# Optimization experiments

Measured on AMD Instinct MI355X. Metric: run time of the kernel, lower is better.

## Reference

```python
import math
import jax
import jax.numpy as jnp
from jax import lax
import numpy as np

D_MODEL = 2048
BATCH = 4
SEQ = 2048
DEPTH = 2

HEAD_DIM = 128
N_HEADS = D_MODEL // HEAD_DIM
GLA_HEADS = N_HEADS // 4
DIFF_HEADS = (N_HEADS - GLA_HEADS) // 2
MOBA_HEADS = N_HEADS - GLA_HEADS - DIFF_HEADS
DIFF_QK_DIM = HEAD_DIM // 2
DIFF_Q_BLOCK = 128
GLA_DK = HEAD_DIM // 2
GLA_DV = HEAD_DIM
GLA_GATE_RANK = 16
GLA_TAU = 16.0
GLA_CHUNK = 64
MOBA_BLOCK = 256
MOBA_TOPK = 3
MOBA_Q_CHUNK = 32
ROPE_THETA = 10000.0
D_FF = ((8 * D_MODEL // 3 + 255) // 256) * 256
PLE_DIM = 256
LN_EPS = 1e-5
DEEPNORM_ALPHA = (2 * DEPTH) ** 0.25
DEEPNORM_BETA = (8 * DEPTH) ** -0.25

_IN_WIDTHS = (
    DIFF_HEADS * 2 * DIFF_QK_DIM,
    DIFF_HEADS * 2 * DIFF_QK_DIM,
    DIFF_HEADS * HEAD_DIM,
    GLA_HEADS * GLA_DK,
    GLA_HEADS * GLA_DK,
    GLA_HEADS * GLA_DV,
    GLA_HEADS * GLA_DV,
    GLA_GATE_RANK,
    MOBA_HEADS * HEAD_DIM,
    MOBA_HEADS * HEAD_DIM,
    MOBA_HEADS * HEAD_DIM,
)
D_IN = int(sum(_IN_WIDTHS))
IN_SPLITS = tuple(int(v) for v in np.cumsum(_IN_WIDTHS)[:-1])
MIX_WIDTH = (DIFF_HEADS + GLA_HEADS + MOBA_HEADS) * HEAD_DIM


def layer_norm(x, g, b):
    xf = x.astype(jnp.float32)
    mu = jnp.mean(xf, axis=-1, keepdims=True)
    var = jnp.mean(jnp.square(xf - mu), axis=-1, keepdims=True)
    return ((xf - mu) * lax.rsqrt(var + LN_EPS) * g + b).astype(x.dtype)


def rms_norm(x, g):
    xf = x.astype(jnp.float32)
    return (xf * lax.rsqrt(jnp.mean(xf * xf, axis=-1, keepdims=True) + LN_EPS) * g).astype(x.dtype)


def swiglu(h, w_gate, w_up, w_down):
    return (jax.nn.silu(h @ w_gate) * (h @ w_up)) @ w_down


def to_heads(t, n, d):
    b, s, _ = t.shape
    return t.reshape(b, s, n, d).transpose(0, 2, 1, 3)


def rope(t, positions):
    d = t.shape[-1]
    inv = ROPE_THETA ** (-jnp.arange(0, d, 2, dtype=jnp.float32) / d)
    ang = positions.astype(jnp.float32)[:, None, :, None] * inv
    cos, sin = jnp.cos(ang), jnp.sin(ang)
    tf = t.astype(jnp.float32)
    t1, t2 = tf[..., : d // 2], tf[..., d // 2:]
    return jnp.concatenate([t1 * cos - t2 * sin, t2 * cos + t1 * sin], axis=-1).astype(t.dtype)


def diff_attention(q1, q2, k1, k2, v, lam):
    b, h, s, dqk = q1.shape
    scale = dqk ** -0.5
    key_pos = jnp.arange(s)

    def block(i):
        qs = i * DIFF_Q_BLOCK
        q1b = lax.dynamic_slice_in_dim(q1, qs, DIFF_Q_BLOCK, axis=2)
        q2b = lax.dynamic_slice_in_dim(q2, qs, DIFF_Q_BLOCK, axis=2)
        mask = (qs + jnp.arange(DIFF_Q_BLOCK))[:, None] >= key_pos[None, :]
        s1 = jnp.einsum('bhqd,bhkd->bhqk', q1b, k1).astype(jnp.float32) * scale
        s2 = jnp.einsum('bhqd,bhkd->bhqk', q2b, k2).astype(jnp.float32) * scale
        a1 = jax.nn.softmax(jnp.where(mask, s1, -jnp.inf), axis=-1)
        a2 = jax.nn.softmax(jnp.where(mask, s2, -jnp.inf), axis=-1)
        a = (a1 - lam * a2).astype(v.dtype)
        return jnp.einsum('bhqk,bhkd->bhqd', a, v)

    out = lax.map(block, jnp.arange(s // DIFF_Q_BLOCK))
    return jnp.moveaxis(out, 0, 2).reshape(b, h, s, v.shape[-1])


def gla_chunked(q, k, v, log_a):
    dtype = v.dtype
    q, k, v, log_a = (t.astype(jnp.float32) for t in (q, k, v, log_a))
    b, h, s, dk = q.shape
    dv = v.shape[-1]
    n = s // GLA_CHUNK
    chunk = lambda t: jnp.moveaxis(t.reshape(b, h, n, GLA_CHUNK, t.shape[-1]), 2, 0)
    causal = jnp.tril(jnp.ones((GLA_CHUNK, GLA_CHUNK), dtype=bool))

    def step(state, inp):
        qc, kc, vc, gc = inp
        cum = jnp.cumsum(gc, axis=-2)
        inter = jnp.einsum('bhik,bhkv->bhiv', qc * jnp.exp(cum), state)
        rel = cum[:, :, :, None, :] - cum[:, :, None, :, :]
        decay = jnp.exp(jnp.where(causal[:, :, None], rel, -jnp.inf))
        att = jnp.einsum('bhik,bhjk,bhijk->bhij', qc, kc, decay)
        out = inter + jnp.einsum('bhij,bhjv->bhiv', att, vc)
        last = cum[:, :, -1:, :]
        new_state = jnp.exp(last[:, :, 0, :])[..., None] * state + jnp.einsum(
            'bhjk,bhjv->bhkv', kc * jnp.exp(last - cum), vc)
        return new_state, out

    state0 = jnp.zeros((b, h, dk, dv), jnp.float32)
    _, out = lax.scan(step, state0, (chunk(q), chunk(k), chunk(v), chunk(log_a)))
    return jnp.moveaxis(out, 0, 2).reshape(b, h, s, dv).astype(dtype)


def moba_attention(q, k, v):
    b, h, s, d = q.shape
    scale = d ** -0.5
    nb = -(-s // MOBA_BLOCK)
    pad = nb * MOBA_BLOCK - s
    kp = jnp.pad(k, ((0, 0), (0, 0), (0, pad), (0, 0)))
    vp = jnp.pad(v, ((0, 0), (0, 0), (0, pad), (0, 0)))
    kb = kp.reshape(b, h, nb, MOBA_BLOCK, d)
    vb = vp.reshape(b, h, nb, MOBA_BLOCK, d)
    kmean = jnp.mean(kb.astype(jnp.float32), axis=3)
    kt = min(MOBA_TOPK, nb)
    bi = jnp.arange(b)[:, None, None, None]
    hi = jnp.arange(h)[None, :, None, None]

    def chunk(c):
        qs = c * MOBA_Q_CHUNK
        own = qs // MOBA_BLOCK
        qc = lax.dynamic_slice_in_dim(q, qs, MOBA_Q_CHUNK, axis=2)
        gate = jnp.einsum('bhqd,bhnd->bhqn', qc.astype(jnp.float32), kmean)
        gate = jnp.where(jnp.arange(nb) < own, gate, -jnp.inf)
        _, idx = lax.top_k(gate, kt)
        valid = jnp.repeat(jnp.arange(kt) < own, MOBA_BLOCK)
        ksel = kb[bi, hi, idx]
        vsel = vb[bi, hi, idx]
        s_sel = jnp.einsum('bhqd,bhqrkd->bhqrk', qc, ksel).astype(jnp.float32) * scale
        s_sel = jnp.where(valid, s_sel.reshape(b, h, MOBA_Q_CHUNK, kt * MOBA_BLOCK), -jnp.inf)
        kown = lax.dynamic_slice_in_dim(kp, own * MOBA_BLOCK, MOBA_BLOCK, axis=2)
        vown = lax.dynamic_slice_in_dim(vp, own * MOBA_BLOCK, MOBA_BLOCK, axis=2)
        own_mask = (own * MOBA_BLOCK + jnp.arange(MOBA_BLOCK))[None, :] <= (qs + jnp.arange(MOBA_Q_CHUNK))[:, None]
        s_own = jnp.einsum('bhqd,bhkd->bhqk', qc, kown).astype(jnp.float32) * scale
        s_own = jnp.where(own_mask, s_own, -jnp.inf)
        probs = jax.nn.softmax(jnp.concatenate([s_sel, s_own], axis=-1), axis=-1).astype(v.dtype)
        p_sel = probs[..., : kt * MOBA_BLOCK].reshape(b, h, MOBA_Q_CHUNK, kt, MOBA_BLOCK)
        p_own = probs[..., kt * MOBA_BLOCK:]
        return (jnp.einsum('bhqrk,bhqrkd->bhqd', p_sel, vsel)
                + jnp.einsum('bhqk,bhkd->bhqd', p_own, vown))

    out = lax.map(chunk, jnp.arange(s // MOBA_Q_CHUNK))
    return jnp.moveaxis(out, 0, 2).reshape(b, h, s, d)


def token_mix(h, positions, w_in, w_out, diff_lambda, diff_norm_g, gla_gate_up, gla_gate_b,
              gla_norm_g, layer):
    b, s, _ = h.shape
    proj = h @ w_in
    dq, dk, dv, gq, gk, gv, gr, gg, mq, mk, mv = jnp.split(proj, IN_SPLITS, axis=-1)

    lam_init = 0.8 - 0.6 * math.exp(-0.3 * layer)
    lf = diff_lambda.astype(jnp.float32)
    lam = jnp.exp(jnp.sum(lf[0] * lf[1])) - jnp.exp(jnp.sum(lf[2] * lf[3])) + lam_init
    dq = dq.reshape(b, s, DIFF_HEADS, 2, DIFF_QK_DIM).transpose(0, 2, 3, 1, 4)
    dk = dk.reshape(b, s, DIFF_HEADS, 2, DIFF_QK_DIM).transpose(0, 2, 3, 1, 4)
    q1, q2 = rope(dq[:, :, 0], positions), rope(dq[:, :, 1], positions)
    k1, k2 = rope(dk[:, :, 0], positions), rope(dk[:, :, 1], positions)
    o_diff = diff_attention(q1, q2, k1, k2, to_heads(dv, DIFF_HEADS, HEAD_DIM), lam)
    o_diff = rms_norm(o_diff.transpose(0, 2, 1, 3), diff_norm_g) * (1.0 - lam_init)
    o_diff = o_diff.reshape(b, s, DIFF_HEADS * HEAD_DIM)

    log_a = jax.nn.log_sigmoid(gg @ gla_gate_up + gla_gate_b) / GLA_TAU
    o_gla = gla_chunked(to_heads(gq, GLA_HEADS, GLA_DK) * (GLA_DK ** -0.5),
                        to_heads(gk, GLA_HEADS, GLA_DK),
                        to_heads(gv, GLA_HEADS, GLA_DV),
                        to_heads(log_a, GLA_HEADS, GLA_DK))
    o_gla = rms_norm(o_gla.transpose(0, 2, 1, 3), gla_norm_g).reshape(b, s, GLA_HEADS * GLA_DV)
    o_gla = o_gla * jax.nn.silu(gr)

    o_moba = moba_attention(rope(to_heads(mq, MOBA_HEADS, HEAD_DIM), positions),
                            rope(to_heads(mk, MOBA_HEADS, HEAD_DIM), positions),
                            to_heads(mv, MOBA_HEADS, HEAD_DIM))
    o_moba = o_moba.transpose(0, 2, 1, 3).reshape(b, s, MOBA_HEADS * HEAD_DIM)

    return jnp.concatenate([o_diff, o_gla, o_moba], axis=-1) @ w_out


def setup_inputs(seed: int = 0) -> dict:
    key = jax.random.key(seed)
    ks = jax.random.split(key, 21)
    nrm = lambda k, shape, scale: jax.random.normal(k, shape, jnp.float32) * scale
    beta = DEEPNORM_BETA
    return {
        "x": nrm(ks[0], (BATCH, SEQ, D_MODEL), 1.0),
        "p": nrm(ks[1], (DEPTH, BATCH, SEQ, PLE_DIM), 1.0),
        "positions": jnp.broadcast_to(jnp.arange(SEQ, dtype=jnp.int32)[None, :], (BATCH, SEQ)),
        "w_in": nrm(ks[2], (DEPTH, D_MODEL, D_IN), D_MODEL ** -0.5),
        "w_out": nrm(ks[3], (DEPTH, MIX_WIDTH, D_MODEL), beta * MIX_WIDTH ** -0.5),
        "diff_lambda": nrm(ks[4], (DEPTH, 4, DIFF_QK_DIM), 0.1),
        "diff_norm_g": 1.0 + nrm(ks[5], (DEPTH, HEAD_DIM), 0.02),
        "gla_gate_up": nrm(ks[6], (DEPTH, GLA_GATE_RANK, GLA_HEADS * GLA_DK), GLA_GATE_RANK ** -0.5),
        "gla_gate_b": nrm(ks[7], (DEPTH, GLA_HEADS * GLA_DK), 0.1),
        "gla_norm_g": 1.0 + nrm(ks[8], (DEPTH, GLA_DV), 0.02),
        "ffn1_gate": nrm(ks[9], (DEPTH, D_MODEL, D_FF), D_MODEL ** -0.5),
        "ffn1_up": nrm(ks[10], (DEPTH, D_MODEL, D_FF), D_MODEL ** -0.5),
        "ffn1_down": nrm(ks[11], (DEPTH, D_FF, D_MODEL), beta * D_FF ** -0.5),
        "ffn2_gate": nrm(ks[12], (DEPTH, D_MODEL, D_FF), D_MODEL ** -0.5),
        "ffn2_up": nrm(ks[13], (DEPTH, D_MODEL, D_FF), D_MODEL ** -0.5),
        "ffn2_down": nrm(ks[14], (DEPTH, D_FF, D_MODEL), beta * D_FF ** -0.5),
        "w_pe": nrm(ks[15], (DEPTH, PLE_DIM, D_MODEL), beta * PLE_DIM ** -0.5),
        "w_pg": nrm(ks[16], (DEPTH, D_MODEL, D_MODEL), D_MODEL ** -0.5),
        "ln_g": 1.0 + nrm(ks[17], (DEPTH, 4, D_MODEL), 0.02),
        "ln_b": nrm(ks[18], (DEPTH, 4, D_MODEL), 0.02),
    }


def reference(x, p, positions, w_in, w_out, diff_lambda, diff_norm_g, gla_gate_up, gla_gate_b,
              gla_norm_g, ffn1_gate, ffn1_up, ffn1_down, ffn2_gate, ffn2_up, ffn2_down,
              w_pe, w_pg, ln_g, ln_b):
    a = DEEPNORM_ALPHA
    for i in range(DEPTH):
        x = layer_norm(a * x + 0.5 * swiglu(x, ffn1_gate[i], ffn1_up[i], ffn1_down[i]), ln_g[i, 0], ln_b[i, 0])
# ... rest of the reference not shown
```

## Files before the change

kernel.hip:

```cpp
#include <hip/hip_runtime.h>
#include <hip/hip_cooperative_groups.h>
#include <cstdio>
#include <cstdint>
namespace cg = cooperative_groups;

#define LAS __attribute__((address_space(3)))
typedef unsigned short bf16_t;
typedef short bf16x8 __attribute__((ext_vector_type(8)));
typedef float f32x2 __attribute__((ext_vector_type(2)));
typedef float f32x4 __attribute__((ext_vector_type(4)));
typedef float f32x16 __attribute__((ext_vector_type(16)));
typedef unsigned u32x2 __attribute__((ext_vector_type(2)));
typedef unsigned u32x4 __attribute__((ext_vector_type(4)));

constexpr int NB = 4, SEQ = 2048, DM = 2048, MTOK = NB * SEQ, FF = 5632, DIN = 6160, PLE = 256, DEPTH = 2;
constexpr int PROJW = 4096;
constexpr int C_DQ = 0, C_DK = 768, C_MQ = 1536, C_MK = 2304, C_GQ = 3072, C_GK = 3328, C_GR = 3584;
constexpr int W_DQ = 0, W_DK = 768, W_DV = 1536, W_GQ = 2304, W_GK = 2560, W_GV = 2816, W_GR = 3328, W_GG = 3840, W_MQ = 3856, W_MK = 4624, W_MV = 5392;
constexpr float LN_EPS = 1e-5f;
constexpr float ALPHA = 1.4142135623730951f;
constexpr float LOG2E = 1.4426950408889634f;
constexpr float NEG_BIG = -1.0e30f;

constexpr size_t MiB = 1u << 20;
// ... 363 lines not shown
    { const float* p = a->in[1]; bf16_t* pb = (bf16_t*)(c.ws + WS_PB);
      for (int m = c.gw; m < 2 * MTOK; m += c.NGW) { const f32x4 v = *((const f32x4*)(p + (size_t)m * PLE) + c.lane); u32x2 w; w.x = pk_bf16(v.x, v.y); w.y = pk_bf16(v.z, v.w); *((u32x2*)(pb + (size_t)m * PLE) + c.lane) = w; } }
    { const int* pos = (const int*)a->in[2]; float* r128 = (float*)(c.ws + WS_R128); float* r64 = (float*)(c.ws + WS_R64);
      const int gt = c.gw * 64 + c.lane, NT = c.NGW * 64;
      for (int idx = gt; idx < MTOK * 64; idx += NT) { const int m = idx >> 6, f = idx & 63;
          const float inv = exp2f(-(float)f * (13.287712379549449f / 64.f));
          const float ang = (float)pos[m] * inv;
          const double rev = (double)ang * 0.15915494309189535; const float fr = (float)(rev - rint(rev));
          const float cv = __builtin_amdgcn_cosf(fr), sv = __builtin_amdgcn_sinf(fr);
          r128[2 * idx] = cv; r128[2 * idx + 1] = sv;
          if ((f & 1) == 0) { const int i2 = m * 32 + (f >> 1); r64[2 * i2] = cv; r64[2 * i2 + 1] = sv; } } }
    { const int gt = c.gw * 64 + c.lane, NT = c.NGW * 64;
      for (int idx = gt; idx < 2 * 16 * DM; idx += NT) { const int l = idx / (16 * DM), rr = (idx / DM) & 15, k = idx % DM;
          ((bf16_t*)(c.ws + WS_W + (size_t)l * WL_SIZE + WL_GG))[rr * DM + k] = (bf16_t)(pk_bf16(a->in[3][(size_t)l * DM * DIN + (size_t)k * DIN + W_GG + rr], 0.f) & 0xffffu); } }
}

__device__ __forceinline__ void ln_phase(const Ctx& c, const float* z, float* xo, bf16_t* xbo, const float* g, const float* b) {
    for (int m = c.gw; m < MTOK; m += c.NGW) {
        const f32x4* zr = (const f32x4*)(z + (size_t)m * DM) + c.lane;
        f32x4 v[8]; float s = 0.f;
#pragma unroll
        for (int j = 0; j < 8; ++j) { v[j] = zr[64 * j]; s += (v[j].x + v[j].y) + (v[j].z + v[j].w); }
        const float mean = wave_sum(s) * (1.f / DM); float s2 = 0.f;
#pragma unroll
        for (int j = 0; j < 8; ++j) { v[j] = v[j] - mean; s2 += (v[j].x * v[j].x + v[j].y * v[j].y) + (v[j].z * v[j].z + v[j].w * v[j].w); }
        const float rstd = 1.f / sqrtf(wave_sum(s2) * (1.f / DM) + LN_EPS);
        f32x4* xr = (f32x4*)(xo + (size_t)m * DM) + c.lane;
#pragma unroll
        for (int j = 0; j < 8; ++j) { const f32x4 gv = ((const f32x4*)g)[c.lane + 64 * j], bv = ((const f32x4*)b)[c.lane + 64 * j]; const f32x4 o = v[j] * rstd * gv + bv; xr[64 * j] = o;
            if (xbo) { u32x2 w; w.x = pk_bf16(o.x, o.y); w.y = pk_bf16(o.z, o.w); ((u32x2*)(xbo + (size_t)m * DM) + c.lane)[64 * j] = w; } }
    }
}

__device__ __forceinline__ void gg_phase(const Ctx& c, const bf16_t* xb, const bf16_t* wgg, float* gg) {
    const int row = c.lane & 15, quad = c.lane >> 4;
    for (int t = c.gw; t < MTOK / 16; t += c.NGW) {
        f32x4 acc = {0.f, 0.f, 0.f, 0.f};
        const bf16_t* ap = xb + (size_t)(t * 16 + row) * DM + quad * 8; const bf16_t* bp = wgg + (size_t)row * DM + quad * 8;
#pragma unroll 8
        for (int k0 = 0; k0 < DM; k0 += 32) { const bf16x8 av = *(const bf16x8*)(ap + k0), bv = *(const bf16x8*)(bp + k0); acc = __builtin_amdgcn_mfma_f32_16x16x32_bf16(av, bv, acc, 0, 0, 0); }
#pragma unroll
        for (int j = 0; j < 4; ++j) gg[(size_t)(t * 16 + quad * 4 + j) * 16 + row] = acc[j];
    }
}

__device__ __forceinline__ int perm23(int t) { return (t & ~12) | ((t & 4) << 1) | ((t & 8) >> 1); }
__device__ __forceinline__ void post_phase(const Ctx& c, ArgsP a, int l) {
    const bf16_t* proj = (const bf16_t*)(c.ws + WS_PROJ); const float* gg = (const float*)(c.ws + WS_GG);
    bf16_t* QT = (bf16_t*)(c.ws + WS_QT); bf16_t* KT = (bf16_t*)(c.ws + WS_KT); bf16_t* KTT = (bf16_t*)(c.ws + WS_KTT);
    float* EL = (float*)(c.ws + WS_EL); bf16_t* KM = (bf16_t*)(c.ws + WS_KM);
    const float* gate_up = a->in[7] + (size_t)l * 16 * 256; const float* gate_b = a->in[8] + (size_t)l * 256;
    for (int task = c.gw; task < 512 + 192; task += c.NGW) {
        if (task < 512) {
            const int bh = task >> 5, ch = task & 31, b = bh >> 2, hh = bh & 3, k = c.lane;
            float up[16];
#pragma unroll
            for (int r = 0; r < 16; ++r) up[r] = gate_up[r * 256 + hh * 64 + k];
            const float bias = gate_b[hh * 64 + k];
            float cum = 0.f;
            const int tok0 = b * SEQ + ch * 64; const size_t rb = (size_t)bh * SEQ + ch * 64;
            for (int t8 = 0; t8 < 8; ++t8) {
                unsigned kk[8];
#pragma unroll
                for (int tt = 0; tt < 8; ++tt) { const int t = t8 * 8 + tt; const int tok = tok0 + t;
                    const f32x4* gp = (const f32x4*)(gg + (size_t)tok * 16);
                    float pre = bias;
#pragma unroll
                    for (int q = 0; q < 4; ++q) { const f32x4 gv = gp[q]; pre += gv.x * up[4 * q] + gv.y * up[4 * q + 1] + gv.z * up[4 * q + 2] + gv.w * up[4 * q + 3]; }
                    const float ls = fminf(pre, 0.f) - log1pf(expf(-fabsf(pre)));
                    cum += ls * (1.f / 16.f);
                    const float qv = bf2f(proj[(size_t)tok * PROJW + C_GQ + hh * 64 + k]), kv = bf2f(proj[(size_t)tok * PROJW + C_GK + hh * 64 + k]);
                    const float qt = qv * expf(cum) * 0.125f, kt = kv * expf(-cum);
                    const bf16_t qb = (bf16_t)(pk_bf16(qt, 0.f) & 0xffffu), kb = (bf16_t)(pk_bf16(kt, 0.f) & 0xffffu);
                    QT[(rb + t) * 64 + k] = qb; KT[(rb + t) * 64 + k] = kb; kk[tt] = kb; }
                bf16_t* dst = KTT + ((size_t)(bh * 32 + ch) * 64 + k) * 64 + (t8 >> 2) * 32;
                const int t8l = t8 & 3;
                u32x2 w0, w1; w0.x = kk[0] | (kk[1] << 16); w0.y = kk[2] | (kk[3] << 16); w1.x = kk[4] | (kk[5] << 16); w1.y = kk[6] | (kk[7] << 16);
                *(u32x2*)(dst + (t8l >> 1) * 16 + 0 * 8 + (t8l & 1) * 4) = w0;
                *(u32x2*)(dst + (t8l >> 1) * 16 + 1 * 8 + (t8l & 1) * 4) = w1;
            }
            EL[(size_t)(bh * 32 + ch) * 64 + k] = expf(cum);
            asm volatile("s_waitcnt vmcnt(0)" ::: "memory");
            {
                const int r = c.lane & 31, h = c.lane >> 5;
                const bf16_t* QTb = QT + rb * 64; const bf16_t* KTb = KT + rb * 64; const bf16_t* KTTb = KTT + (size_t)(bh * 32 + ch) * 4096;
                f32x16 x00, x01, x11;
#pragma unroll
                for (int i = 0; i < 16; ++i) { x00[i] = 0.f; x01[i] = 0.f; x11[i] = 0.f; }
#pragma unroll
                for (int ks = 0; ks < 4; ++ks) {
                    const bf16x8 k0 = *(const bf16x8*)(KTb + (size_t)r * 64 + 16 * ks + 8 * h), k1 = *(const bf16x8*)(KTb + (size_t)(32 + r) * 64 + 16 * ks + 8 * h);
                    const bf16x8 q0 = *(const bf16x8*)(QTb + (size_t)r * 64 + 16 * ks + 8 * h), q1 = *(const bf16x8*)(QTb + (size_t)(32 + r) * 64 + 16 * ks + 8 * h);
                    x00 = MFMA32(k0, q0, x00); x01 = MFMA32(k0, q1, x01); x11 = MFMA32(k1, q1, x11);
                }
#pragma unroll
                for (int i = 0; i < 16; ++i) if (crow(i, h) > r) { x00[i] = 0.f; x11[i] = 0.f; }
                const bf16x8 p00a = pack8(x00, 0), p00b = pack8(x00, 1), p01a = pack8(x01, 0), p01b = pack8(x01, 1), p11a = pack8(x11, 0), p11b = pack8(x11, 1);
                bf16x8 ka0[4], ka1[4];
#pragma unroll
                for (int ts = 0; ts < 4; ++ts) { ka0[ts] = *(const bf16x8*)(KTTb + (size_t)r * 64 + 16 * ts + 8 * h); ka1[ts] = *(const bf16x8*)(KTTb + (size_t)(32 + r) * 64 + 16 * ts + 8 * h); }
                float* OI = (float*)(c.ws + WS_OI) + (rb) * 128; float* DST = (float*)(c.ws + WS_DST) + (size_t)(bh * 32 + ch) * 8192;
                const bf16_t* VTb = (const bf16_t*)(c.ws + WS_VT) + (size_t)(768 + hh * 128 + r) * MTOK + (size_t)tok0 + 8 * h;
                for (int sl = 0; sl < 4; ++sl) {
                    bf16x8 vb[4];
#pragma unroll
                    for (int ts = 0; ts < 4; ++ts) vb[ts] = *(const bf16x8*)(VTb + (size_t)(32 * sl) * MTOK + 16 * ts);
                    f32x16 o0, o1, d0, d1;
#pragma unroll
                    for (int i = 0; i < 16; ++i) { o0[i] = 0.f; o1[i] = 0.f; d0[i] = 0.f; d1[i] = 0.f; }
                    o0 = MFMA32(vb[0], p00a, o0); o0 = MFMA32(vb[1], p00b, o0);
                    o1 = MFMA32(vb[0], p01a, o1); o1 = MFMA32(vb[1], p01b, o1); o1 = MFMA32(vb[2], p11a, o1); o1 = MFMA32(vb[3], p11b, o1);
#pragma unroll
                    for (int ts = 0; ts < 4; ++ts) { d0 = MFMA32(vb[ts], ka0[ts], d0); d1 = MFMA32(vb[ts], ka1[ts], d1); }
#pragma unroll
                    for (int q = 0; q < 4; ++q) { f32x4 v0, v1; v0.x = o0[4 * q]; v0.y = o0[4 * q + 1]; v0.z = o0[4 * q + 2]; v0.w = o0[4 * q + 3]; v1.x = o1[4 * q]; v1.y = o1[4 * q + 1]; v1.z = o1[4 * q + 2]; v1.w = o1[4 * q + 3];
                        *(f32x4*)(OI + (size_t)r * 128 + 32 * sl + 8 * q + 4 * h) = v0; *(f32x4*)(OI + (size_t)(32 + r) * 128 + 32 * sl + 8 * q + 4 * h) = v1; }
#pragma unroll
                    for (int i = 0; i < 16; ++i) { DST[(size_t)(32 * sl + crow(i, h)) * 64 + r] = d0[i]; DST[(size_t)(32 * sl + crow(i, h)) * 64 + 32 + r] = d1[i]; }
                }
            }
        } else {
            const int t2 = task - 512, b = t2 / 48, hd = (t2 / 8) % 6, blk = t2 & 7;
            const bf16_t* kp = proj + (size_t)(b * SEQ + blk * 256) * PROJW + C_MK + hd * 128 + 2 * c.lane;
            float s0 = 0.f, s1 = 0.f;
#pragma unroll 8
            for (int t = 0; t < 256; ++t) { const unsigned w = *(const unsigned*)(kp + (size_t)t * PROJW); s0 += bflo(w); s1 += bfhi(w); }
            *(unsigned*)(KM + (size_t)((b * 6 + hd) * 8 + blk) * 128 + 2 * c.lane) = pk_bf16(s0 * (1.f / 256.f), s1 * (1.f / 256.f));
        }
    }
}

template <int DQ, bool QLDS>
__device__ __forceinline__ void attn_pass(const bf16_t* qrow  , const bf16_t* kbase  , const bf16_t* vbase  ,
                                          int qt, int own, unsigned selmask, int r, int h, f32x16 (&O)[4], LAS unsigned char* wlds  ) {
    constexpr int NKS = DQ / 16;
    bf16x8 qf[QLDS ? 1 : NKS];
    if constexpr (QLDS) {
#pragma unroll
        for (int ks = 0; ks < NKS; ++ks) *(LAS bf16x8*)(wlds + ks * 1024) = *(const bf16x8*)(qrow + 16 * ks);
    } else {
#pragma unroll
        for (int ks = 0; ks < NKS; ++ks) qf[ks] = *(const bf16x8*)(qrow + 16 * ks);
    }
#pragma unroll
    for (int t = 0; t < 4; ++t)
#pragma unroll
        for (int i = 0; i < 16; ++i) O[t][i] = 0.f;
    unsigned bmask = 0u;
    for (int n = 0; n < own; ++n) if (__ballot((selmask >> n) & 1u) != 0ull) bmask |= 1u << n;
    bmask |= 0xffffff00u | (0xffu & ~((1u << own) - 1u));
    bmask = (unsigned)__builtin_amdgcn_readfirstlane((int)bmask);
    float m = NEG_BIG, l = 0.f;
    int kt = 8 * __builtin_ctz(bmask);
    bf16x8 kf[NKS];
    { const bf16_t* kp = kbase + (size_t)(kt * 32) * PROJW;
#pragma unroll
      for (int ks = 0; ks < NKS; ++ks) kf[ks] = *(const bf16x8*)(kp + 16 * ks); }
    while (kt <= qt) {
        int nk = kt + 1;
        if ((nk & 7) == 0) { const unsigned rem = bmask >> (nk >> 3); nk += 8 * __builtin_ctz(rem); }
        const int n = kt >> 3;
        const bool vis = (n >= own) || ((selmask >> n) & 1u);
        bf16x8 vf[8];
        const bf16_t* vp = vbase + kt * 32;
#pragma unroll
        for (int t = 0; t < 4; ++t) { vf[2 * t] = *(const bf16x8*)(vp + (size_t)(32 * t) * MTOK); vf[2 * t + 1] = *(const bf16x8*)(vp + (size_t)(32 * t) * MTOK + 16); }
        __builtin_amdgcn_sched_barrier(0);
        f32x16 s;
#pragma unroll
        for (int i = 0; i < 16; ++i) s[i] = 0.f;
        if constexpr (QLDS) {
            LAS unsigned char* ql = wlds; asm volatile("" : "+v"(ql));
#pragma unroll
            for (int ks = 0; ks < NKS; ++ks) { const bf16x8 qq = *(const LAS bf16x8*)(ql + ks * 1024); s = MFMA32(kf[ks], qq, s); }
        } else {
#pragma unroll
            for (int ks = 0; ks < NKS; ++ks) s = MFMA32(kf[ks], qf[ks], s);
        }
        __builtin_amdgcn_sched_barrier(0);
        { const int pk = nk <= qt ? nk : qt; const bf16_t* kp = kbase + (size_t)(pk * 32) * PROJW;
#pragma unroll
          for (int ks = 0; ks < NKS; ++ks) kf[ks] = *(const bf16x8*)(kp + 16 * ks); }
        __builtin_amdgcn_sched_barrier(0);
        if (kt == qt) {
#pragma unroll
            for (int i = 0; i < 16; ++i) if (crow(i, h) > r) s[i] = NEG_BIG;
        }
        if (!vis) {
#pragma unroll
            for (int i = 0; i < 16; ++i) s[i] = NEG_BIG;
        }
        float mx = s[0];
#pragma unroll
        for (int i = 1; i < 16; ++i) mx = fmaxf(mx, s[i]);
        mx = fmaxf(mx, __shfl_xor(mx, 32));
        if (__ballot(mx > m + 8.f) != 0ull) {
            const float mn = fmaxf(m, mx), alpha = fexp2(m - mn); m = mn; l *= alpha;
#pragma unroll
            for (int t = 0; t < 4; ++t) O[t] = O[t] * alpha;
        }
        float ls = 0.f;
#pragma unroll
        for (int i = 0; i < 16; ++i) { s[i] = fexp2(s[i] - m); ls += s[i]; }
        l += ls;
        const bf16x8 p0 = pack8(s, 0), p1 = pack8(s, 1);
#pragma unroll
        for (int t = 0; t < 4; ++t) { O[t] = MFMA32(vf[2 * t], p0, O[t]); O[t] = MFMA32(vf[2 * t + 1], p1, O[t]); }
        kt = nk;
    }
    l += __shfl_xor(l, 32);
    const float inv = 1.f / l;
#pragma unroll
    for (int t = 0; t < 4; ++t) O[t] = O[t] * inv;
}

__device__ __forceinline__ void store_o(bf16_t* orow  , const f32x16 (&O)[4]) {
#pragma unroll
    for (int t = 0; t < 4; ++t)
#pragma unroll
        for (int q = 0; q < 4; ++q) { u32x2 w; w.x = pk_bf16(O[t][4 * q], O[t][4 * q + 1]); w.y = pk_bf16(O[t][4 * q + 2], O[t][4 * q + 3]); *(u32x2*)(orow + 32 * t + 8 * q) = w; }
}

__device__ __forceinline__ void diff_task(const Ctx& c, ArgsP a, int l, int bh, int qt) {
    const int b = bh / 6, hd = bh % 6, r = c.lane & 31, h = c.lane >> 5;
    const bf16_t* proj = (const bf16_t*)(c.ws + WS_PROJ); const bf16_t* VT = (const bf16_t*)(c.ws + WS_VT); bf16_t* mix = (bf16_t*)(c.ws + WS_MIX);
    const float* lf = a->in[5] + (size_t)l * 256;
    const float d1 = wave_sum(lf[c.lane] * lf[64 + c.lane]), d2 = wave_sum(lf[128 + c.lane] * lf[192 + c.lane]);
    const float lam_init = 0.8f - 0.6f * expf(-0.3f * (float)l);
    const float lam = expf(d1) - expf(d2) + lam_init;
    const size_t tokq = (size_t)b * SEQ + qt * 32 + r;
    const bf16_t* kb = proj + ((size_t)b * SEQ + r) * PROJW + C_DK + hd * 128 + 8 * h;
    const bf16_t* vb = VT + (size_t)(hd * 128 + r) * MTOK + (size_t)b * SEQ + 8 * h;
    f32x16 O1[4];
    LAS unsigned char* wl = c.lds + c.wave * 16384 + c.lane * 16;
    {
        f32x16 O2[4];
        attn_pass<64, false>(proj + tokq * PROJW + C_DQ + hd * 128 + 64 + 8 * h, kb + 64, vb, qt, 0, 0u, r, h, O2, wl);
#pragma unroll
        for (int t = 0; t < 4; ++t)
#pragma unroll
            for (int q = 0; q < 4; ++q) { f32x4 v; v.x = O2[t][4 * q]; v.y = O2[t][4 * q + 1]; v.z = O2[t][4 * q + 2]; v.w = O2[t][4 * q + 3]; *(LAS f32x4*)(wl + (t * 4 + q) * 1024) = v; }
    }
    attn_pass<64, false>(proj + tokq * PROJW + C_DQ + hd * 128 + 8 * h, kb, vb, qt, 0, 0u, r, h, O1, wl);
    float ss = 0.f;
#pragma unroll
    for (int t = 0; t < 4; ++t)
#pragma unroll
        for (int q = 0; q < 4; ++q) { const f32x4 o2 = *(const LAS f32x4*)(wl + (t * 4 + q) * 1024);
            float v;
            v = O1[t][4 * q] - lam * o2.x; O1[t][4 * q] = v; ss += v * v;
            v = O1[t][4 * q + 1] - lam * o2.y; O1[t][4 * q + 1] = v; ss += v * v;
            v = O1[t][4 * q + 2] - lam * o2.z; O1[t][4 * q + 2] = v; ss += v * v;
            v = O1[t][4 * q + 3] - lam * o2.w; O1[t][4 * q + 3] = v; ss += v * v; }
    ss += __shfl_xor(ss, 32);
    const float rs = (1.f - lam_init) / sqrtf(ss * (1.f / 128.f) + LN_EPS);
    const float* gn = a->in[6] + (size_t)l * 128 + 4 * h;
#pragma unroll
    for (int t = 0; t < 4; ++t)
#pragma unroll
        for (int q = 0; q < 4; ++q) { const f32x4 gv = *(const f32x4*)(gn + 32 * t + 8 * q);
            O1[t][4 * q] *= rs * gv.x; O1[t][4 * q + 1] *= rs * gv.y; O1[t][4 * q + 2] *= rs * gv.z; O1[t][4 * q + 3] *= rs * gv.w; }
    store_o(mix + tokq * DM + hd * 128 + 4 * h, O1);
}

__device__ __forceinline__ void moba_task(const Ctx& c, int bh, int qt) {
    const int b = bh / 6, hd = bh % 6, r = c.lane & 31, h = c.lane >> 5;
    const bf16_t* proj = (const bf16_t*)(c.ws + WS_PROJ); const bf16_t* VT = (const bf16_t*)(c.ws + WS_VT); bf16_t* mix = (bf16_t*)(c.ws + WS_MIX);
    const bf16_t* KM = (const bf16_t*)(c.ws + WS_KM) + (size_t)(b * 6 + hd) * 8 * 128;
    const size_t tokq = (size_t)b * SEQ + qt * 32 + r;
    const bf16_t* qrow = proj + tokq * PROJW + C_MQ + hd * 128 + 8 * h;
    const int own = qt >> 3;
    unsigned selmask = 0u;
    if (own > 3) {
        f32x16 g;
#pragma unroll
        for (int i = 0; i < 16; ++i) g[i] = 0.f;
#pragma unroll
        for (int ks = 0; ks < 8; ++ks) { bf16x8 kf = {0, 0, 0, 0, 0, 0, 0, 0}; if (r < 8) kf = *(const bf16x8*)(KM + r * 128 + 16 * ks + 8 * h);
            const bf16x8 qf = *(const bf16x8*)(qrow + 16 * ks); g = MFMA32(kf, qf, g); }
        float gate[8];
#pragma unroll
        for (int i = 0; i < 4; ++i) { const float mine = g[i], other = __shfl_xor(mine, 32); gate[i] = h ? other : mine; gate[4 + i] = h ? mine : other; }
#pragma unroll
        for (int n = 0; n < 8; ++n) { int rank = 0;
#pragma unroll
            for (int mm = 0; mm < 8; ++mm) { if (mm == n) continue; const bool ahead = (gate[mm] > gate[n]) || (gate[mm] == gate[n] && mm < n); rank += (mm < own && ahead) ? 1 : 0; }
            if (n < own && rank < 3) selmask |= 1u << n; }
    } else selmask = 0xffu;
    f32x16 O[4];
    attn_pass<128, true>(qrow, proj + ((size_t)b * SEQ + r) * PROJW + C_MK + hd * 128 + 8 * h, VT + (size_t)(1280 + hd * 128 + r) * MTOK + (size_t)b * SEQ + 8 * h, qt, own, selmask, r, h, O, c.lds + c.wave * 16384 + c.lane * 16);
    store_o(mix + tokq * DM + 1280 + hd * 128 + 4 * h, O);
}

__device__ __forceinline__ void gla_scan_phase(const Ctx& c) {
    const float* DST = (const float*)(c.ws + WS_DST); const float* EL = (const float*)(c.ws + WS_EL); bf16_t* SBT = (bf16_t*)(c.ws + WS_SBT);
    for (int idx = c.gw * 64 + c.lane; idx < 16 * 8192; idx += c.NGW * 64) {
        const int bh = idx >> 13, e = idx & 8191, k = e & 63;
        float S = 0.f;
#pragma unroll 8
        for (int ch = 0; ch < 32; ++ch) {
            const size_t o = (size_t)(bh * 32 + ch) * 8192 + e;
            SBT[o] = (bf16_t)(pk_bf16(S, 0.f) & 0xffffu);
            S = EL[(size_t)(bh * 32 + ch) * 64 + k] * (S + DST[o]);
        }
    }
}
__device__ __forceinline__ void gla_final_task(const Ctx& c, ArgsP a, int l, int bh, int ch) {
    const int r = c.lane & 31, h = c.lane >> 5, b = bh >> 2, hh = bh & 3;
    const bf16_t* QT = (const bf16_t*)(c.ws + WS_QT) + ((size_t)bh * SEQ + ch * 64) * 64;
    const bf16_t* SBT = (const bf16_t*)(c.ws + WS_SBT) + (size_t)(bh * 32 + ch) * 8192;
    const float* OI = (const float*)(c.ws + WS_OI) + ((size_t)bh * SEQ + ch * 64) * 128;
    const bf16_t* proj = (const bf16_t*)(c.ws + WS_PROJ); bf16_t* mix = (bf16_t*)(c.ws + WS_MIX);
    const float* gn = a->in[9] + (size_t)l * 128 + 4 * h;
    for (int it = 0; it < 2; ++it) {
        f32x16 acc[4];
        const float* oi = OI + (size_t)(32 * it + r) * 128 + 4 * h;
#pragma unroll
        for (int dt = 0; dt < 4; ++dt)
#pragma unroll
            for (int q = 0; q < 4; ++q) { const f32x4 v = *(const f32x4*)(oi + 32 * dt + 8 * q); acc[dt][4 * q] = v.x; acc[dt][4 * q + 1] = v.y; acc[dt][4 * q + 2] = v.z; acc[dt][4 * q + 3] = v.w; }
#pragma unroll
        for (int ks = 0; ks < 4; ++ks) {
            const bf16x8 qf = *(const bf16x8*)(QT + (size_t)(32 * it + r) * 64 + 16 * ks + 8 * h);
#pragma unroll
            for (int dt = 0; dt < 4; ++dt) { const bf16x8 sf = *(const bf16x8*)(SBT + (size_t)(32 * dt + r) * 64 + 16 * ks + 8 * h); acc[dt] = MFMA32(sf, qf, acc[dt]); }
        }
        float ss = 0.f;
#pragma unroll
        for (int dt = 0; dt < 4; ++dt)
#pragma unroll
            for (int i = 0; i < 16; ++i) ss += acc[dt][i] * acc[dt][i];
        ss += __shfl_xor(ss, 32);
        const float rs = 1.f / sqrtf(ss * (1.f / 128.f) + LN_EPS);
        const size_t tok = (size_t)b * SEQ + ch * 64 + 32 * it + r;
        const bf16_t* gp = proj + tok * PROJW + C_GR + hh * 128 + 4 * h; bf16_t* mp = mix + tok * DM + 768 + hh * 128 + 4 * h;
#pragma unroll
        for (int dt = 0; dt < 4; ++dt)
#pragma unroll
            for (int q = 0; q < 4; ++q) { const u32x2 gw = *(const u32x2*)(gp + 32 * dt + 8 * q); const f32x4 gv = *(const f32x4*)(gn + 32 * dt + 8 * q);
                const float g0 = bflo(gw.x), g1 = bfhi(gw.x), g2 = bflo(gw.y), g3 = bfhi(gw.y);
                const float o0 = acc[dt][4 * q] * rs * gv.x * (g0 * fsigmoid(g0)), o1 = acc[dt][4 * q + 1] * rs * gv.y * (g1 * fsigmoid(g1));
                const float o2 = acc[dt][4 * q + 2] * rs * gv.z * (g2 * fsigmoid(g2)), o3 = acc[dt][4 * q + 3] * rs * gv.w * (g3 * fsigmoid(g3));
                u32x2 w; w.x = pk_bf16(o0, o1); w.y = pk_bf16(o2, o3); *(u32x2*)(mp + 32 * dt + 8 * q) = w; }
    }
}

__device__ __forceinline__ void attn_phase(const Ctx& c, ArgsP a, int l, int ctr_slot) {
    unsigned* ctr = (unsigned*)(c.ws + WS_CTL) + 64 * ctr_slot;
    for (;;) {
        int t = 0;
        if (c.lane == 0) t = (int)atomicAdd(ctr, 1u);
        t = __builtin_amdgcn_readfirstlane(t);
        if (t >= 3072 + 512) break;
        if (t >= 3072) { gla_final_task(c, a, l, (t - 3072) >> 5, (t - 3072) & 31); continue; }
        const int qt = 63 - t / 48, rem = t % 48;
        if (rem < 24) diff_task(c, a, l, rem, qt); else moba_task(c, rem - 24, qt);
    }
}

#define XB_TMO      128
#define XB_XCNT(j)  (256  + 64 * (j))
#define XB_XSUB(j)  (1280 + 64 * (j))
#define XB_XGEN(j)  (2304 + 64 * (j))
#define XB_TOP      3328
#define XB_TOPGEN   3392
#define XB_SPIN_CAP (1u << 22)
__device__ __forceinline__ unsigned xb_ld(unsigned* p)              { return __hip_atomic_load(p, __ATOMIC_RELAXED, __HIP_MEMORY_SCOPE_AGENT); }
__device__ __forceinline__ unsigned xb_add(unsigned* p, unsigned v) { return __hip_atomic_fetch_add(p, v, __ATOMIC_RELAXED, __HIP_MEMORY_SCOPE_AGENT); }
__device__ __forceinline__ unsigned xb_xcc_id() { return (unsigned)__builtin_amdgcn_s_getreg((3 << 11) | 20) & 0xFu; }
#define XB_SPIN(cond, bar) do { unsigned _sp = 0; while (cond) { __builtin_amdgcn_s_sleep(1); \
    if ((++_sp & 255u) == 0u) { if (xb_ld(&(bar)[XB_TMO])) break; if (_sp > XB_SPIN_CAP) { atomicAdd(&(bar)[XB_TMO], 1u); break; } } } } while (0)
__device__ __forceinline__ void xcd_barrier_complete(unsigned* bar, unsigned x, unsigned G, unsigned& nloc, unsigned& nx) {
    unsigned sum, cnt, mine, sp = 0u;
    for (;;) {
        sum = 0u; cnt = 0u; mine = 0u;
#pragma unroll
        for (unsigned j = 0; j < 16; ++j) { const unsigned cc = xb_ld(&bar[XB_XCNT(j)]); sum += cc; cnt += (cc > 0u) ? 1u : 0u; mine = (j == x) ? cc : mine; }
        if (sum == G) break;
        __builtin_amdgcn_s_sleep(1);
        if ((++sp & 255u) == 0u) { if (xb_ld(&bar[XB_TMO])) break; if (sp > XB_SPIN_CAP) { atomicAdd(&bar[XB_TMO], 1u); break; } }
    }
    nloc = mine > 0u ? mine : 1u; nx = cnt > 0u ? cnt : 1u;
}
__device__ __forceinline__ void xcd_barrier(unsigned* bar, volatile LAS unsigned* st, unsigned G) {
    asm volatile("s_waitcnt vmcnt(0)" ::: "memory");
    __syncthreads();
    if (threadIdx.x == 0) {
        const unsigned x = xb_xcc_id();
        __builtin_amdgcn_s_waitcnt(0);
        unsigned nloc = st[0], nx = st[1];
        if (nloc == 0u) { xcd_barrier_complete(bar, x, G, nloc, nx); st[0] = nloc; st[1] = nx; }
        const unsigned old = xb_add(&bar[XB_XSUB(x)], 1u);
        const unsigned gen = old / nloc;
        if (old + 1u == (gen + 1u) * nloc) {
            __builtin_amdgcn_fence(__ATOMIC_RELEASE, "agent");
            asm volatile("s_waitcnt vmcnt(0)" ::: "memory");
            const unsigned og = xb_add(&bar[XB_TOP], 1u);
            const unsigned tg = og / nx;
            if (og + 1u == (tg + 1u) * nx) xb_add(&bar[XB_TOPGEN], 1u);
            else XB_SPIN(xb_ld(&bar[XB_TOPGEN]) == tg, bar);
            __builtin_amdgcn_fence(__ATOMIC_ACQUIRE, "agent");
            xb_add(&bar[XB_XGEN(x)], 1u);
            asm volatile("s_waitcnt vmcnt(0)" ::: "memory");
        } else {
            XB_SPIN(xb_ld(&bar[XB_XGEN(x)]) == gen, bar);
            __builtin_amdgcn_fence(__ATOMIC_ACQUIRE, "agent");
            asm volatile("s_waitcnt vmcnt(0)" ::: "memory");
        }
    }
    __syncthreads();
}

__global__ void __launch_bounds__(NTHREADS, 2) fwd_megakernel(Args args) {
    extern __shared__ __attribute__((aligned(16))) unsigned char lds_raw[];
    cg::grid_group grid = cg::this_grid();
    ArgsP ap0 = (ArgsP)__builtin_amdgcn_kernarg_segment_ptr();
    const int ph_lo = ap0->ph_lo, ph_hi = ap0->ph_hi, use_sync = ap0->use_sync;
    {
        volatile LAS unsigned* st0 = (volatile LAS unsigned*)((LAS unsigned char*)lds_raw + 131072 + 512);
        if (threadIdx.x == 0) { st0[0] = 0u; st0[1] = 0u; (void)xb_add((unsigned*)(ap0->ws + WS_CTL) + 4096 + XB_XCNT(xb_xcc_id()), 1u); }
        __syncthreads();
    }
    for (int ph = ph_lo; ph < ph_hi; ++ph) {
        if (ph > ph_lo && use_sync) {
            if (ph == ph_lo + 1) grid.sync();
            else xcd_barrier((unsigned*)(ap0->ws + WS_CTL) + 4096, (volatile LAS unsigned*)((LAS unsigned char*)lds_raw + 131072 + 512), gridDim.x);
        }
        ArgsP ap = ap0; asm volatile("" : "+s"(ap));
        int tid_ = threadIdx.x; asm volatile("" : "+v"(tid_));
        unsigned char* ws = ap->ws;
        int bid_ = blockIdx.x, G_ = gridDim.x; asm volatile("" : "+s"(bid_), "+s"(G_));
        Ctx c; c.tid = tid_; c.lane = c.tid & 63; c.wave = __builtin_amdgcn_readfirstlane(c.tid >> 6); c.G = G_; c.bid = bid_;
        c.gw = c.bid * NWAVES + c.wave; c.NGW = c.G * NWAVES; c.lds = (LAS unsigned char*)lds_raw; c.ws = ws;
        float* X = (float*)(ws + WS_X); bf16_t* XB = (bf16_t*)(ws + WS_XB); bf16_t* HB = (bf16_t*)(ws + WS_H); float* E1 = (float*)(ws + WS_H);
        bf16_t* PROJ = (bf16_t*)(ws + WS_PROJ); bf16_t* VT = (bf16_t*)(ws + WS_VT); bf16_t* MIX = (bf16_t*)(ws + WS_MIX);
        if (ph == 0) { prologue(ap, c);
#ifdef DUP_PROLOGUE
            prologue(ap, c);
#endif
            continue; }
        const int l = (ph - 1) / 14; int s = (ph - 1) % 14;
        if (s == 5) { gla_scan_phase(c); continue; }
        if (s > 5) --s;
        unsigned char* wl = ws + WS_W + (size_t)l * WL_SIZE;
        const float* lng = ap->in[18] + (size_t)l * 4 * DM; const float* lnb = ap->in[19] + (size_t)l * 4 * DM;
        const float* xsrc = (l == 0 && s <= 1) ? ap->in[0] : X;
        if (s == 0 || s == 8) {
            pg8::Gemm g{XB, (const bf16_t*)(wl + (s == 0 ? WL_GU1 : WL_GU2)), MTOK, 2 * FF, DM}; pg8::StaticOrder S; S.init(MTOK, 2 * FF, c.G, c.bid);
            pg8::EpiSwiGLU E{HB};
            pg8::gemm_phase<pg8::EpiSwiGLU, pg8::StaticOrder, true, true>(c.lds, g, S, E, c.tid);
#ifdef DUP_GU
            if (s == 0) pg8::gemm_phase<pg8::EpiSwiGLU, pg8::StaticOrder, true, true>(c.lds, g, S, E, c.tid);
#endif
        } else if (s == 1 || s == 9) {
            pg8::Gemm g{HB, (const bf16_t*)(wl + (s == 1 ? WL_D1 : WL_D2)), MTOK, DM, FF}; pg8::StaticOrder S; S.init(MTOK, DM, c.G, c.bid);
            pg8::EpiResid E{xsrc, X, ALPHA, 0.5f};
            pg8::gemm_phase<pg8::EpiResid, pg8::StaticOrder, false, true>(c.lds, g, S, E, c.tid);
        } else if (s == 2 || s == 7 || s == 10 || s == 12) {
            const int which = (s == 2) ? 0 : (s == 7) ? 1 : (s == 10) ? 2 : 3;
            const bool final_ln = (l == DEPTH - 1 && s == 12);
            ln_phase(c, X, final_ln ? ap->out : X, final_ln ? nullptr : XB, lng + which * DM, lnb + which * DM);
        } else if (s == 3) {
            { pg8::Gemm g{XB, (const bf16_t*)(wl + WL_IN), MTOK, PROJW, DM}; pg8::StaticOrder S; S.init(MTOK, PROJW, c.G, c.bid);
              pg8::EpiProj E{PROJ, (const float*)(ws + WS_R128), (const float*)(ws + WS_R64)};
              pg8::gemm_phase<pg8::EpiProj, pg8::StaticOrder, true, true>(c.lds, g, S, E, c.tid);
#ifdef DUP_IN
              pg8::gemm_phase<pg8::EpiProj, pg8::StaticOrder, true, true>(c.lds, g, S, E, c.tid);
#endif
            }
            { pg8::Gemm g{(const bf16_t*)(wl + WL_V), XB, DM, MTOK, DM}; pg8::StaticOrder S; S.init(DM, MTOK, c.G, c.bid);
              pg8::EpiVt E{VT};
              pg8::gemm_phase<pg8::EpiVt, pg8::StaticOrder, false, true>(c.lds, g, S, E, c.tid); }
            gg_phase(c, XB, (const bf16_t*)(wl + WL_GG), (float*)(ws + WS_GG));
        } else if (s == 4) {
            post_phase(c, ap, l);
#ifdef DUP_POST
            post_phase(c, ap, l);
#endif
        } else if (s == 5) {
            attn_phase(c, ap, l, 1 + l);
#ifdef DUP_ATTN
            attn_phase(c, ap, l, 3 + l);
#endif
        } else if (s == 6) {
            pg8::Gemm g{MIX, (const bf16_t*)(wl + WL_OUT), MTOK, DM, DM}; pg8::StaticOrder S; S.init(MTOK, DM, c.G, c.bid);
            pg8::EpiResid E{X, X, ALPHA, 1.0f};
            pg8::gemm_phase<pg8::EpiResid, pg8::StaticOrder, false, true>(c.lds, g, S, E, c.tid);
        } else if (s == 11) {
            { pg8::Gemm g{(const bf16_t*)(ws + WS_PB) + (size_t)l * MTOK * PLE, (const bf16_t*)(wl + WL_PE), MTOK, DM, PLE}; pg8::StaticOrder S; S.init(MTOK, DM, c.G, c.bid);
              pg8::EpiF32 E{E1};
              pg8::gemm_phase<pg8::EpiF32, pg8::StaticOrder, false, true>(c.lds, g, S, E, c.tid); }
            { pg8::Gemm g{XB, (const bf16_t*)(wl + WL_PG), MTOK, DM, DM}; pg8::StaticOrder S; S.init(MTOK, DM, c.G, c.bid);
              pg8::EpiGate E{X, X, E1, ALPHA};
              pg8::gemm_phase<pg8::EpiGate, pg8::StaticOrder, false, true>(c.lds, g, S, E, c.tid); }
        }
    }
}

extern "C" void kernel_launch(void* const* d_in, const int* in_sizes, int n_in, void* d_out, int out_size, void* d_ws, size_t ws_size, hipStream_t stream) {
    static int grid = 0;
    if (grid == 0) {
        if (n_in != 20 || in_sizes[0] != MTOK * DM || out_size != MTOK * DM || ws_size < WS_END) {
            fprintf(stderr, "kernel_launch: unexpected shapes (n_in %d, in0 %d, out %d, ws %zu need %zu)\n", n_in, n_in > 0 ? in_sizes[0] : -1, out_size, ws_size, (size_t)WS_END); grid = -1; return; }
        int dev = 0, cus = 0, per_cu = 0;
        hipGetDevice(&dev); hipDeviceGetAttribute(&cus, hipDeviceAttributeMultiprocessorCount, dev);
        hipFuncSetAttribute((const void*)fwd_megakernel, hipFuncAttributeMaxDynamicSharedMemorySize, LDS_BYTES);
        hipOccupancyMaxActiveBlocksPerMultiprocessor(&per_cu, (const void*)fwd_megakernel, NTHREADS, LDS_BYTES);
        if (per_cu < 1) { fprintf(stderr, "kernel_launch: occupancy query says %d blocks per CU\n", per_cu); per_cu = 1; }
        (void)hipGetLastError();
        grid = cus * per_cu;
        fprintf(stderr, "kernel_launch: grid %d (cus %d x %d)\n", grid, cus, per_cu);
    }
    if (grid < 0) return;
    hipMemsetAsync((char*)d_ws + WS_CTL, 0, 1 * MiB, stream);
    Args a{};
    for (int i = 0; i < 20; ++i) a.in[i] = (const float*)d_in[i];
    a.out = (float*)d_out; a.ws = (unsigned char*)d_ws; a.ph_lo = 0; a.ph_hi = 29; a.use_sync = 1; a.pad = 0;
    void* kargs[] = {&a};
    hipError_t e = hipLaunchCooperativeKernel((const void*)fwd_megakernel, dim3(grid), dim3(NTHREADS), kargs, LDS_BYTES, stream);
    if (e != hipSuccess) fprintf(stderr, "cooperative launch failed: %s (grid %d)\n", hipGetErrorString(e), grid);
}
```

Baseline: 4.318 ms.

## Partition attention work queues per XCD and prefetch V tiles in MoBA loop

The single global atomic work counter for the attention phase is split into eight per-XCD queues. Each XCD first drains the tasks for its own subset of heads, so K/V data for a head stays in that XCD's L2, then steals from the other queues. The MoBA/diff inner loop now software-pipelines the V-tile loads one iteration ahead, like the K loads. It also uses tree-shaped max/sum reductions and moves the cross-half max shuffle inside the rescale branch. These changes add more counter slots and register pressure. Skipping the shuffle can leave the row max inconsistent between the two halves of the wave, and the rescale threshold has to absorb that.

```diff
diff --git a/kernel.hip b/kernel.hip
--- a/kernel.hip
+++ b/kernel.hip
@@ -539,20 +539,19 @@
     bmask = (unsigned)__builtin_amdgcn_readfirstlane((int)bmask);
     float m = NEG_BIG, l = 0.f;
     int kt = 8 * __builtin_ctz(bmask);
-    bf16x8 kf[NKS];
+    bf16x8 kf[NKS], vf[8];
     { const bf16_t* kp = kbase + (size_t)(kt * 32) * PROJW;
 #pragma unroll
-      for (int ks = 0; ks < NKS; ++ks) kf[ks] = *(const bf16x8*)(kp + 16 * ks); }
+      for (int ks = 0; ks < NKS; ++ks) kf[ks] = *(const bf16x8*)(kp + 16 * ks);
+      const bf16_t* vp = vbase + kt * 32;
+#pragma unroll
+      for (int t = 0; t < 4; ++t) { vf[2 * t] = *(const bf16x8*)(vp + (size_t)(32 * t) * MTOK); vf[2 * t + 1] = *(const bf16x8*)(vp + (size_t)(32 * t) * MTOK + 16); } }
     while (kt <= qt) {
         int nk = kt + 1;
         if ((nk & 7) == 0) { const unsigned rem = bmask >> (nk >> 3); nk += 8 * __builtin_ctz(rem); }
+        const int pk = nk <= qt ? nk : qt;
         const int n = kt >> 3;
         const bool vis = (n >= own) || ((selmask >> n) & 1u);
-        bf16x8 vf[8];
-        const bf16_t* vp = vbase + kt * 32;
-#pragma unroll
-        for (int t = 0; t < 4; ++t) { vf[2 * t] = *(const bf16x8*)(vp + (size_t)(32 * t) * MTOK); vf[2 * t + 1] = *(const bf16x8*)(vp + (size_t)(32 * t) * MTOK + 16); }
-        __builtin_amdgcn_sched_barrier(0);
         f32x16 s;
 #pragma unroll
         for (int i = 0; i < 16; ++i) s[i] = 0.f;
@@ -565,7 +564,7 @@
             for (int ks = 0; ks < NKS; ++ks) s = MFMA32(kf[ks], qf[ks], s);
         }
         __builtin_amdgcn_sched_barrier(0);
-        { const int pk = nk <= qt ? nk : qt; const bf16_t* kp = kbase + (size_t)(pk * 32) * PROJW;
+        { const bf16_t* kp = kbase + (size_t)(pk * 32) * PROJW;
 #pragma unroll
           for (int ks = 0; ks < NKS; ++ks) kf[ks] = *(const bf16x8*)(kp + 16 * ks); }
         __builtin_amdgcn_sched_barrier(0);
@@ -577,22 +576,24 @@
 #pragma unroll
             for (int i = 0; i < 16; ++i) s[i] = NEG_BIG;
         }
-        float mx = s[0];
-#pragma unroll
-        for (int i = 1; i < 16; ++i) mx = fmaxf(mx, s[i]);
-        mx = fmaxf(mx, __shfl_xor(mx, 32));
+        float mx = fmaxf(fmaxf(fmaxf(s[0], s[1]), fmaxf(s[2], s[3])), fmaxf(fmaxf(s[4], s[5]), fmaxf(s[6], s[7])));
+        mx = fmaxf(mx, fmaxf(fmaxf(fmaxf(s[8], s[9]), fmaxf(s[10], s[11])), fmaxf(fmaxf(s[12], s[13]), fmaxf(s[14], s[15]))));
         if (__ballot(mx > m + 8.f) != 0ull) {
+            mx = fmaxf(mx, __shfl_xor(mx, 32));
             const float mn = fmaxf(m, mx), alpha = fexp2(m - mn); m = mn; l *= alpha;
 #pragma unroll
             for (int t = 0; t < 4; ++t) O[t] = O[t] * alpha;
         }
-        float ls = 0.f;
-#pragma unroll
-        for (int i = 0; i < 16; ++i) { s[i] = fexp2(s[i] - m); ls += s[i]; }
-        l += ls;
+#pragma unroll
+        for (int i = 0; i < 16; ++i) s[i] = fexp2(s[i] - m);
+        l += ((s[0] + s[1]) + (s[2] + s[3])) + ((s[4] + s[5]) + (s[6] + s[7])) + ((s[8] + s[9]) + (s[10] + s[11])) + ((s[12] + s[13]) + (s[14] + s[15]));
         const bf16x8 p0 = pack8(s, 0), p1 = pack8(s, 1);
 #pragma unroll
         for (int t = 0; t < 4; ++t) { O[t] = MFMA32(vf[2 * t], p0, O[t]); O[t] = MFMA32(vf[2 * t + 1], p1, O[t]); }
+        __builtin_amdgcn_sched_barrier(0);
+        { const bf16_t* vp = vbase + pk * 32;
+#pragma unroll
+          for (int t = 0; t < 4; ++t) { vf[2 * t] = *(const bf16x8*)(vp + (size_t)(32 * t) * MTOK); vf[2 * t + 1] = *(const bf16x8*)(vp + (size_t)(32 * t) * MTOK + 16); } }
         kt = nk;
     }
     l += __shfl_xor(l, 32);
@@ -733,15 +734,20 @@
 }
 
 __device__ __forceinline__ void attn_phase(const Ctx& c, ArgsP a, int l, int ctr_slot) {
-    unsigned* ctr = (unsigned*)(c.ws + WS_CTL) + 64 * ctr_slot;
-    for (;;) {
-        int t = 0;
-        if (c.lane == 0) t = (int)atomicAdd(ctr, 1u);
-        t = __builtin_amdgcn_readfirstlane(t);
-        if (t >= 3072 + 512) break;
-        if (t >= 3072) { gla_final_task(c, a, l, (t - 3072) >> 5, (t - 3072) & 31); continue; }
-        const int qt = 63 - t / 48, rem = t % 48;
-        if (rem < 24) diff_task(c, a, l, rem, qt); else moba_task(c, rem - 24, qt);
+    unsigned* ctr0 = (unsigned*)(c.ws + WS_CTL) + 64 * ctr_slot;
+    const int myq = (int)(__builtin_amdgcn_s_getreg((3 << 11) | 20) & 7u);
+    for (int qi = 0; qi < 8; ++qi) {
+        const int q = (myq + qi) & 7;
+        unsigned* ctr = ctr0 + 64 * q;
+        for (;;) {
+            int t = 0;
+            if (c.lane == 0) t = (int)atomicAdd(ctr, 1u);
+            t = __builtin_amdgcn_readfirstlane(t);
+            if (t >= 448) break;
+            if (t >= 384) { const int f = (t - 384) * 8 + q; gla_final_task(c, a, l, f >> 5, f & 31); continue; }
+            const int grp = t / 192, u = t % 192, qt = 63 - u / 3, j = grp * 3 + u % 3, hh48 = j * 8 + q;
+            if (hh48 < 24) diff_task(c, a, l, hh48, qt); else moba_task(c, hh48 - 24, qt);
+        }
     }
 }
 
@@ -865,9 +871,9 @@
             post_phase(c, ap, l);
 #endif
         } else if (s == 5) {
-            attn_phase(c, ap, l, 1 + l);
+            attn_phase(c, ap, l, 1 + 16 * l);
 #ifdef DUP_ATTN
-            attn_phase(c, ap, l, 3 + l);
+            attn_phase(c, ap, l, 9 + 16 * l);
 #endif
         } else if (s == 6) {
             pg8::Gemm g{MIX, (const bf16_t*)(wl + WL_OUT), MTOK, DM, DM}; pg8::StaticOrder S; S.init(MTOK, DM, c.G, c.bid);
```

Result: faster. 4.221 ms (-2.2%).
